# Kernel optimization log

Hardware: AMD Instinct MI355X
Metric: run time of the kernel (lower is better)

The kernel has to match this reference:

```python
"""Hybrid diffusion / flow-matching backbone: DEPTH layers with parallel head groups.

Each layer applies an adaLN-modulated RMSNorm, then ONE combined input projection whose
columns are split among three token mixers running side by side on the same normalised input:
  A) differential attention (6 heads, 2-D axial rotary),
  B) chunked spatial-gating MLP (gMLP style, 4 channel groups, 128-position chunks, bidirectional),
  C) multi-head latent attention (6 heads, low-rank q / kv compression, decoupled 2-D rotary key).
Head-group outputs are concatenated and sent through ONE output projection, gated residual add,
then an adaLN-modulated RMSNorm + squared-ReLU MLP, gated residual add.
Context tokens are an un-noised prefix through the same weights, modulated by c_ctx; they read
only context, latent tokens read context + latent in one softmax. Final RMSNorm on the latent stream.

Inputs: x (BATCH, SEQ, D_MODEL), c (BATCH, D_MODEL), ctx (BATCH, CTX_LEN, D_MODEL), c_ctx (D_MODEL,),
plus per-layer parameters stacked on a leading DEPTH axis.
Output: (BATCH, SEQ, D_MODEL) latent stream.
"""
import math
import jax, jax.numpy as jnp
from jax import lax
import numpy as np

D_MODEL = 2048
BATCH = 4
SEQ = 2048
DEPTH = 2

CTX_LEN = 256
GRID_W = 64
Q_BLOCK = 128
EPS = 1e-6
ROPE_THETA = 10000.0

DA_HEADS = 6
DA_QK_DIM = 64
DA_V_DIM = 2 * DA_QK_DIM
DA_WIDTH = DA_HEADS * DA_V_DIM
DA_QK_COLS = DA_HEADS * 2 * DA_QK_DIM
DA_SCALE = DA_QK_DIM ** -0.5

GM_GROUPS = 4
GM_CH = 128
GM_CHUNK = 128
GM_WIDTH = GM_GROUPS * GM_CH

MLA_HEADS = 6
MLA_Q_RANK = 512
MLA_KV_RANK = 512
MLA_NOPE = 128
MLA_ROPE = 64
MLA_V = 128
MLA_WIDTH = MLA_HEADS * MLA_V
MLA_SCALE = (MLA_NOPE + MLA_ROPE) ** -0.5

ROT_DIM = 64
MIX_WIDTH = DA_WIDTH + GM_WIDTH + MLA_WIDTH
IN_SIZES = (DA_QK_COLS, DA_QK_COLS, DA_WIDTH, GM_WIDTH, GM_WIDTH, MLA_Q_RANK, MLA_KV_RANK, MLA_ROPE)
IN_COLS = sum(IN_SIZES)
D_FF = 4 * D_MODEL


def rms_norm(x, g):
    xf = x.astype(jnp.float32)
    y = xf * lax.rsqrt(jnp.mean(xf * xf, axis=-1, keepdims=True) + EPS)
    return (y * g.astype(jnp.float32)).astype(x.dtype)


def modulate(h, shift, scale):
    return h * (1.0 + scale) + shift


def axial_rope_tables(rows):
    row = jnp.repeat(jnp.arange(rows, dtype=jnp.float32), GRID_W)
    col = jnp.tile(jnp.arange(GRID_W, dtype=jnp.float32), rows)
    n_f = ROT_DIM // 4
    inv = ROPE_THETA ** (-jnp.arange(n_f, dtype=jnp.float32) / n_f)
    ang = jnp.concatenate([row[:, None] * inv, col[:, None] * inv], axis=-1)
    return jnp.cos(ang), jnp.sin(ang)


def apply_rope(x, cos, sin):
    extra = x.ndim - 3
    cs = cos.reshape(cos.shape[:1] + (1,) * extra + cos.shape[1:]).astype(x.dtype)
    sn = sin.reshape(sin.shape[:1] + (1,) * extra + sin.shape[1:]).astype(x.dtype)
    xp = x.reshape(x.shape[:-1] + (x.shape[-1] // 2, 2))
    x0, x1 = xp[..., 0], xp[..., 1]
    return jnp.stack([x0 * cs - x1 * sn, x0 * sn + x1 * cs], axis=-1).reshape(x.shape)


def split_in(z):
    offs = [int(o) for o in np.cumsum(IN_SIZES)[:-1]]
    return jnp.split(z, offs, axis=-1)


def over_query_blocks(fn, *qs):
    b, n = qs[0].shape[:2]
    nb = n // Q_BLOCK
    blocks = tuple(jnp.moveaxis(q.reshape((b, nb, Q_BLOCK) + q.shape[2:]), 1, 0) for q in qs)
    out = lax.map(lambda blk: fn(*blk), blocks)
    out = jnp.moveaxis(out, 0, 1)
    return out.reshape((b, n) + out.shape[3:])


def diff_attention(q, k, v, lam, scale):
    s = jnp.einsum('bqhcd,bkhcd->bhcqk', q, k).astype(jnp.float32) * scale
    p = jax.nn.softmax(s, axis=-1)
    w = p[:, :, 0] - lam * p[:, :, 1]
    return jnp.einsum('bhqk,bkhd->bqhd', w.astype(v.dtype), v)


def mla_attention(q_nope, q_rope, k_nope, k_rope, v, scale):
    s = (jnp.einsum('bqhd,bkhd->bhqk', q_nope, k_nope)
         + jnp.einsum('bqhr,bkr->bhqk', q_rope, k_rope)).astype(jnp.float32) * scale
    p = jax.nn.softmax(s, axis=-1).astype(v.dtype)
    return jnp.einsum('bhqk,bkhd->bqhd', p, v)


def chunk_spatial_gating(u, v, w_spatial, b_spatial):
    b, n = u.shape[:2]
    vb = v.reshape(b, n // GM_CHUNK, GM_CHUNK, GM_GROUPS, GM_CH)
    mixed = jnp.einsum('gpq,bmqgc->bmpgc', w_spatial, vb) + b_spatial.T[None, None, :, :, None]
    return (u * mixed.reshape(b, n, GM_GROUPS, GM_CH)).reshape(b, n, GM_WIDTH)


def keys_values(z, g_mla_kv, w_mla_ukv, rope):
    b, n, _ = z.shape
    _, k, v, _, _, _, ckv, kr = split_in(z)
    k = k.reshape(b, n, DA_HEADS, 2, DA_QK_DIM)
    v = v.reshape(b, n, DA_HEADS, DA_V_DIM)
    kv = (rms_norm(ckv, g_mla_kv) @ w_mla_ukv).reshape(b, n, MLA_HEADS, MLA_NOPE + MLA_V)
    k_nope, v_mla = kv[..., :MLA_NOPE], kv[..., MLA_NOPE:]
    if rope is not None:
        cos, sin = rope
        k = apply_rope(k, cos, sin)
        kr = apply_rope(kr, cos, sin)
    return k, v, k_nope, kr, v_mla


def queries_and_gating(z, g_gm_v, w_spatial, b_spatial, g_mla_q, w_mla_uq, rope):
    b, n, _ = z.shape
    q, _, _, gu, gv, cq, _, _ = split_in(z)
    q = q.reshape(b, n, DA_HEADS, 2, DA_QK_DIM)
    qm = (rms_norm(cq, g_mla_q) @ w_mla_uq).reshape(b, n, MLA_HEADS, MLA_NOPE + MLA_ROPE)
    q_nope, q_rope = qm[..., :MLA_NOPE], qm[..., MLA_NOPE:]
    if rope is not None:
        cos, sin = rope
        q = apply_rope(q, cos, sin)
        q_rope = apply_rope(q_rope, cos, sin)
    u = jax.nn.gelu(gu, approximate=False).reshape(b, n, GM_GROUPS, GM_CH)
    v = rms_norm(jax.nn.gelu(gv, approximate=False).reshape(b, n, GM_GROUPS, GM_CH), g_gm_v)
    gated = chunk_spatial_gating(u, v, w_spatial, b_spatial)
    return q, q_nope, q_rope, gated


def diff_head_out(o, g_da_sub, lam_init):
    b, n = o.shape[:2]
    return (rms_norm(o, g_da_sub) * (1.0 - lam_init)).reshape(b, n, DA_WIDTH)


def sq_relu_mlp(h, w_fc1, w_fc2):
    return jnp.square(jax.nn.relu(h @ w_fc1)) @ w_fc2


def setup_inputs(seed: int = 0) -> dict:
    key = jax.random.key(seed)
    ks = jax.random.split(key, 25)
    f32 = jnp.float32

    def nrm(k, shape, scale):
        return jax.random.normal(k, shape, f32) * scale

    def gain(k, shape):
        return 1.0 + 0.02 * jax.random.normal(k, shape, f32)

    return {
        'x': nrm(ks[0], (BATCH, SEQ, D_MODEL), 1.0),
        'c': nrm(ks[1], (BATCH, D_MODEL), 1.0),
        'ctx': nrm(ks[2], (BATCH, CTX_LEN, D_MODEL), 1.0),
        'c_ctx': nrm(ks[3], (D_MODEL,), 1.0),
        'w_mod': nrm(ks[4], (DEPTH, D_MODEL, 6 * D_MODEL), 0.5 * D_MODEL ** -0.5),
        'b_mod': nrm(ks[5], (DEPTH, 6 * D_MODEL), 0.01),
        'g_norm_mix': gain(ks[6], (DEPTH, D_MODEL)),
        'g_norm_mlp': gain(ks[7], (DEPTH, D_MODEL)),
        'w_in': nrm(ks[8], (DEPTH, D_MODEL, IN_COLS), D_MODEL ** -0.5),
        'lam_q1': nrm(ks[9], (DEPTH, DA_QK_DIM), 0.1),
        'lam_k1': nrm(ks[10], (DEPTH, DA_QK_DIM), 0.1),
        'lam_q2': nrm(ks[11], (DEPTH, DA_QK_DIM), 0.1),
        'lam_k2': nrm(ks[12], (DEPTH, DA_QK_DIM), 0.1),
        'g_da_sub': gain(ks[13], (DEPTH, DA_V_DIM)),
        'g_gm_v': gain(ks[14], (DEPTH, GM_GROUPS, GM_CH)),
        'w_spatial': nrm(ks[15], (DEPTH, GM_GROUPS, GM_CHUNK, GM_CHUNK), GM_CHUNK ** -0.5),
        'b_spatial': gain(ks[16], (DEPTH, GM_GROUPS, GM_CHUNK)),
        'g_mla_q': gain(ks[17], (DEPTH, MLA_Q_RANK)),
        'w_mla_uq': nrm(ks[18], (DEPTH, MLA_Q_RANK, MLA_HEADS * (MLA_NOPE + MLA_ROPE)), MLA_Q_RANK ** -0.5),
        'g_mla_kv': gain(ks[19], (DEPTH, MLA_KV_RANK)),
        'w_mla_ukv': nrm(ks[20], (DEPTH, MLA_KV_RANK, MLA_HEADS * (MLA_NOPE + MLA_V)), MLA_KV_RANK ** -0.5),
        'w_out': nrm(ks[21], (DEPTH, MIX_WIDTH, D_MODEL), MIX_WIDTH ** -0.5),
        'w_fc1': nrm(ks[22], (DEPTH, D_MODEL, D_FF), D_MODEL ** -0.5),
        'w_fc2': nrm(ks[23], (DEPTH, D_FF, D_MODEL), D_FF ** -0.5),
        'g_final': gain(ks[24], (D_MODEL,)),
    }


def reference(x, c, ctx, c_ctx, w_mod, b_mod, g_norm_mix, g_norm_mlp, w_in,
              lam_q1, lam_k1, lam_q2, lam_k2, g_da_sub, g_gm_v, w_spatial, b_spatial,
              g_mla_q, w_mla_uq, g_mla_kv, w_mla_ukv, w_out, w_fc1, w_fc2, g_final):
    n = x.shape[1]
    rows = n // GRID_W
    rope = axial_rope_tables(rows)
    xc = ctx
    sc_lat = jax.nn.silu(c)
    sc_ctx = jax.nn.silu(c_ctx)

    for l in range(DEPTH):
        update_ctx = l < DEPTH - 1
        lam_init = 0.8 - 0.6 * math.exp(-0.3 * l)
        f32 = jnp.float32
        lam = (jnp.exp(jnp.sum(lam_q1[l].astype(f32) * lam_k1[l].astype(f32)))
               - jnp.exp(jnp.sum(lam_q2[l].astype(f32) * lam_k2[l].astype(f32))) + lam_init)

        mod = sc_lat @ w_mod[l] + b_mod[l]
        mod_c = sc_ctx @ w_mod[l] + b_mod[l]
        sh1, sc1, gt1, sh2, sc2, gt2 = jnp.split(mod[:, None, :], 6, axis=-1)
        csh1, csc1, cgt1, csh2, csc2, cgt2 = jnp.split(mod_c, 6, axis=-1)

        h = modulate(rms_norm(x, g_norm_mix[l]), sh1, sc1)
        hc = modulate(rms_norm(xc, g_norm_mix[l]), csh1, csc1)
        z = h @ w_in[l]
        zc = hc @ w_in[l]

        k, v, kn, kr, vm = keys_values(z, g_mla_kv[l], w_mla_ukv[l], rope)
        kc, vc, knc, krc, vmc = keys_values(zc, g_mla_kv[l], w_mla_ukv[l], None)
        q, qn, qr, gated = queries_and_gating(z, g_gm_v[l], w_spatial[l], b_spatial[l],
                                              g_mla_q[l], w_mla_uq[l], rope)

        k_all = jnp.concatenate([kc, k], axis=1)
        v_all = jnp.concatenate([vc, v], axis=1)
        kn_all = jnp.concatenate([knc, kn], axis=1)
        kr_all = jnp.concatenate([krc, kr], axis=1)
        vm_all = jnp.concatenate([vmc, vm], axis=1)
        o_da = over_query_blocks(lambda qb: diff_attention(qb, k_all, v_all, lam, DA_SCALE), q)
        o_mla = over_query_blocks(
            lambda qnb, qrb: mla_attention(qnb, qrb, kn_all, kr_all, vm_all, MLA_SCALE), qn, qr)
        heads = jnp.concatenate([diff_head_out(o_da, g_da_sub[l], lam_init), gated,
                                 o_mla.reshape(o_mla.shape[0], n, MLA_WIDTH)], axis=-1)
        x = x + gt1 * (heads @ w_out[l])

        h2 = modulate(rms_norm(x, g_norm_mlp[l]), sh2, sc2)
        x = x + gt2 * sq_relu_mlp(h2, w_fc1[l], w_fc2[l])

        if update_ctx:
            qc, qnc, qrc, gated_c = queries_and_gating(zc, g_gm_v[l], w_spatial[l], b_spatial[l],
                                                       g_mla_q[l], w_mla_uq[l], None)
            o_da_c = diff_attention(qc, kc, vc, lam, DA_SCALE)
            o_mla_c = mla_attention(qnc, qrc, knc, krc, vmc, MLA_SCALE)
            heads_c = jnp.concatenate([diff_head_out(o_da_c, g_da_sub[l], lam_init), gated_c,
                                       o_mla_c.reshape(o_mla_c.shape[0], CTX_LEN, MLA_WIDTH)], axis=-1)
            xc = xc + cgt1 * (heads_c @ w_out[l])
            h2c = modulate(rms_norm(xc, g_norm_mlp[l]), csh2, csc2)
            xc = xc + cgt2 * sq_relu_mlp(h2c, w_fc1[l], w_fc2[l])

    return rms_norm(x, g_final)
```

## Files before the change

kernel.hip:

```cpp
#include <hip/hip_runtime.h>
#include <hip/hip_cooperative_groups.h>
#include <cstdio>
#include <cstdint>
namespace cg = cooperative_groups;
namespace pg8 {
#define PG8_LAS __attribute__((address_space(3)))
typedef unsigned short bf16_t;
typedef short bf16x8 __attribute__((ext_vector_type(8)));
typedef float f32x4 __attribute__((ext_vector_type(4)));
typedef unsigned u32x4 __attribute__((ext_vector_type(4)));
constexpr int BM = 256, BK = 64, HALF = 128, HTB = HALF * BK * 2  , STAGE_BYTES = 8 * HTB, NXCD = 8, WGM = 8;

__host__ __device__ __forceinline__ int lds_byte(int r, int c) { const int st = (r >> 4) * 2 + (c >> 5), rr = r & 15, cc = c & 31, ob = rr * 64 + cc * 2; return st * 1024 + (ob ^ (((ob >> 9) & 1) << 5)); }
__host__ __device__ __forceinline__ void stage_rc(int b, int& R, int& C) { const int st = b / 1024, sb = b % 1024, swz = sb ^ (((sb >> 9) & 1) << 5); R = (st >> 1) * 16 + swz / 64; C = (st & 1) * 32 + (swz % 64) / 2; }
__host__ __device__ __forceinline__ int perm32(int rho) { const int n = rho >> 4, i = rho & 15; return 8 * (i >> 2) + 4 * n + (i & 3); }

struct Unit { int pm, pn, k0, ks; };
struct Gemm { const bf16_t* A; const bf16_t* Bt; int M, N, K, ld; };

__device__ __forceinline__ unsigned cvt_pk_bf16(float lo, float hi) { unsigned r; asm volatile("v_cvt_pk_bf16_f32 %0, %1, %2" : "=v"(r) : "v"(lo), "v"(hi)); return r; }
typedef float f32x2 __attribute__((ext_vector_type(2)));
__device__ __forceinline__ f32x2 gelu_pk(f32x2 v) {
    const f32x2 av = __builtin_elementwise_abs(v), d = av * 0.2316418882f + 1.0f;
    f32x2 t; t.x = __builtin_amdgcn_rcpf(d.x); t.y = __builtin_amdgcn_rcpf(d.y);
// ... 448 lines not shown
                        if (lat && i >= 128) { const int j0 = (i - 128) >> 1; rope8(v0, v1, ropetab, j0 < 16 ? prow : pcol, j0 & 15); }
                        *(u32x4*)((bf16*)(ws + WS_QMLA) + (size_t)row * 1152 + col) = pack8(v0, v1);
                    }
                }
            }
    }
};
struct EpiResid {
    static constexpr bool PERM = true, AFTER_DRAIN = false;
    unsigned char* ws; const float* xin; const float* cin; const float* gate; bool from_inputs;
    __device__ __forceinline__ void operator()(const f32x4 (&acc)[2][2][4][2], const pg8::Unit& u, int wr, int wc, int fr, int fq) const {
        const int b = u.pm / 9; const bool isctx = (u.pm - b * 9) == 0; const int bsel = isctx ? 4 : b;
        const float* gp = gate + (size_t)bsel * MODW + u.pn * 256 + wc * 32 + 8 * fq;
        f32x4 g[2][2];
#pragma unroll
        for (int bj = 0; bj < 2; ++bj) { g[bj][0] = *(const f32x4*)(gp + bj * 128); g[bj][1] = *(const f32x4*)(gp + bj * 128 + 4); }
#pragma unroll
        for (int ai = 0; ai < 2; ++ai)
#pragma unroll
            for (int m = 0; m < 4; ++m) {
                const int row = u.pm * 256 + ai * 128 + wr * 64 + m * 16 + fr; const int rr = row - b * TOK;
                const float* bp = from_inputs ? (isctx ? cin + (size_t)(b * CTX + rr) * DM : xin + (size_t)(b * SEQ + rr - CTX) * DM) : (const float*)(ws + WS_XW) + (size_t)row * DM;
                float* op = (float*)(ws + WS_XW) + (size_t)row * DM;
#pragma unroll
                for (int bj = 0; bj < 2; ++bj) { const int c = u.pn * 256 + bj * 128 + wc * 32 + 8 * fq;
                    const f32x4 b0 = *(const f32x4*)(bp + c), b1 = *(const f32x4*)(bp + c + 4);
                    *(f32x4*)(op + c) = b0 + g[bj][0] * acc[ai][bj][m][0]; *(f32x4*)(op + c + 4) = b1 + g[bj][1] * acc[ai][bj][m][1]; }
            }
    }
};
struct EpiSlab {
    static constexpr bool PERM = true, AFTER_DRAIN = false;
    float* slab; const float* gate;
    __device__ __forceinline__ void operator()(const f32x4 (&acc)[2][2][4][2], const pg8::Unit& u, int wr, int wc, int fr, int fq) const {
        const int b = u.pm / 9; const float* gp = gate + u.pn * 256 + wc * 32 + 8 * fq;
        f32x4 g[2][2];
#pragma unroll
        for (int bj = 0; bj < 2; ++bj) { g[bj][0] = *(const f32x4*)(gp + bj * 128); g[bj][1] = *(const f32x4*)(gp + bj * 128 + 4); }
#pragma unroll
        for (int ai = 0; ai < 2; ++ai)
#pragma unroll
            for (int m = 0; m < 4; ++m) {
                const int crow_ = b * CTX + ai * 128 + wr * 64 + m * 16 + fr;
                float* op = slab + ((size_t)u.ks * 1024 + crow_) * DM + u.pn * 256 + wc * 32 + 8 * fq;
#pragma unroll
                for (int bj = 0; bj < 2; ++bj) { *(f32x4*)(op + bj * 128) = g[bj][0] * acc[ai][bj][m][0]; *(f32x4*)(op + bj * 128 + 4) = g[bj][1] * acc[ai][bj][m][1]; }
            }
    }
};
struct EpiFc1 {
    static constexpr bool PERM = true, AFTER_DRAIN = false;
    unsigned char* ws;
    __device__ __forceinline__ void operator()(const f32x4 (&acc)[2][2][4][2], const pg8::Unit& u, int wr, int wc, int fr, int fq) const {
#pragma unroll
        for (int ai = 0; ai < 2; ++ai)
#pragma unroll
            for (int m = 0; m < 4; ++m) {
                const int row = u.pm * 256 + ai * 128 + wr * 64 + m * 16 + fr;
#pragma unroll
                for (int bj = 0; bj < 2; ++bj) { const int c = u.pn * 256 + bj * 128 + wc * 32 + 8 * fq;
                    f32x4 v0 = __builtin_elementwise_max(acc[ai][bj][m][0], (f32x4){0.f, 0.f, 0.f, 0.f}), v1 = __builtin_elementwise_max(acc[ai][bj][m][1], (f32x4){0.f, 0.f, 0.f, 0.f});
                    *(u32x4*)((bf16*)(ws + WS_ACT) + (size_t)row * FF + c) = pack8(v0 * v0, v1 * v1); }
            }
    }
};
#define XB_TMO      128
#define XB_XCNT(j)  (256  + 64 * (j))
#define XB_XSUB(j)  (1280 + 64 * (j))
#define XB_XGEN(j)  (2304 + 64 * (j))
#define XB_TOP      3328
#define XB_TOPGEN   3392
#define XCD_BAR_WORDS 3456
#define XB_SPIN_CAP (1u << 18)

__device__ __forceinline__ unsigned xb_ld(unsigned* p)              { return __hip_atomic_load(p, __ATOMIC_RELAXED, __HIP_MEMORY_SCOPE_AGENT); }
__device__ __forceinline__ unsigned xb_add(unsigned* p, unsigned v) { return __hip_atomic_fetch_add(p, v, __ATOMIC_RELAXED, __HIP_MEMORY_SCOPE_AGENT); }
__device__ __forceinline__ unsigned xb_xcc_id() { return (unsigned)__builtin_amdgcn_s_getreg((3 << 11) | 20) & 0xFu; }
#define XB_SPIN(cond, bar) do { unsigned _sp = 0; while (cond) { __builtin_amdgcn_s_sleep(1); \
    if ((++_sp & 255u) == 0u) { if (xb_ld(&(bar)[XB_TMO])) break; if (_sp > XB_SPIN_CAP) { atomicAdd(&(bar)[XB_TMO], 1u); break; } } } } while (0)

struct XcdBarrier {
    unsigned* bar; unsigned x;
    volatile LAS unsigned* st;
};

__device__ __forceinline__ XcdBarrier xcd_barrier_post(unsigned* bar, volatile LAS unsigned* st) {
    XcdBarrier b; b.bar = bar; b.x = xb_xcc_id(); b.st = st;
    if (threadIdx.x == 0) (void)xb_add(&bar[XB_XCNT(b.x)], 1u);
    return b;
}
__device__ __forceinline__ void xcd_barrier_complete(unsigned* bar, unsigned x, unsigned& nloc, unsigned& nx) {
    const unsigned G = gridDim.x * gridDim.y * gridDim.z;
    unsigned sum, cnt, mine, sp = 0u;
    for (;;) {
        sum = 0u; cnt = 0u; mine = 0u;
#pragma unroll
        for (unsigned j = 0; j < 16; ++j) { const unsigned c = xb_ld(&bar[XB_XCNT(j)]); sum += c; cnt += (c > 0u) ? 1u : 0u; mine = (j == x) ? c : mine; }
        if (sum == G) break;
        __builtin_amdgcn_s_sleep(1);
        if ((++sp & 255u) == 0u) { if (xb_ld(&bar[XB_TMO])) break; if (sp > XB_SPIN_CAP) { atomicAdd(&bar[XB_TMO], 1u); break; } }
    }
    nloc = mine > 0u ? mine : 1u; nx = cnt > 0u ? cnt : 1u;
}

__device__ __forceinline__ void xcd_barrier(const XcdBarrier& b) {
    asm volatile("s_waitcnt vmcnt(0)" ::: "memory");
    __syncthreads();
    if (threadIdx.x == 0) {
        unsigned* bar = b.bar;
        __builtin_amdgcn_s_waitcnt(0);
        unsigned nloc = b.st[0], nx = b.st[1];
        if (nloc == 0u) { xcd_barrier_complete(bar, b.x, nloc, nx); b.st[0] = nloc; b.st[1] = nx; }
        const unsigned old = xb_add(&bar[XB_XSUB(b.x)], 1u);
        const unsigned gen = old / nloc;
        if (old + 1u == (gen + 1u) * nloc) {
            __builtin_amdgcn_fence(__ATOMIC_RELEASE, "agent");
            asm volatile("s_waitcnt vmcnt(0)" ::: "memory");
            const unsigned og = xb_add(&bar[XB_TOP], 1u);
            const unsigned tg = og / nx;
            if (og + 1u == (tg + 1u) * nx) xb_add(&bar[XB_TOPGEN], 1u);
            else XB_SPIN(xb_ld(&bar[XB_TOPGEN]) == tg, bar);
            __builtin_amdgcn_fence(__ATOMIC_ACQUIRE, "agent");
            xb_add(&bar[XB_XGEN(b.x)], 1u);
            asm volatile("s_waitcnt vmcnt(0)" ::: "memory");
        } else {
            XB_SPIN(xb_ld(&bar[XB_XGEN(b.x)]) == gen, bar);
            __builtin_amdgcn_fence(__ATOMIC_ACQUIRE, "agent");
            asm volatile("s_waitcnt vmcnt(0)" ::: "memory");
        }
    }
    __syncthreads();
}

namespace att {
#define SBAR() __builtin_amdgcn_sched_barrier(0)
constexpr int V_TILE = 64 * 128 * 2, K_OFF = 2 * V_TILE, K_TILE_MAX = 64 * 192 * 2, WS_OFF = K_OFF + 2 * K_TILE_MAX;
constexpr float THR = 6.0f;
__device__ __forceinline__ int crow(int r, int hi) { return (r & 3) + 8 * (r >> 2) + 4 * hi; }
__device__ __forceinline__ int v_st(int k, int c) { const int kk = (k & ~0xC) | ((k & 4) << 1) | ((k & 8) >> 1); return ((kk >> 3) * 4 + (c >> 5)) * 512 + ((kk & 7) * 32 + (c & 31)) * 2; }
__device__ __forceinline__ int v_rd_base(int lane) { return ((lane & 3) << 3) | (((lane >> 2) & 3) << 6) | (((lane >> 4) & 1) << 5) | (((lane >> 5) & 1) << 8); }
constexpr int v_rd_off(int d0, int ks, int half) { return d0 * 512 + ks * 4096 + half * 2048; }
template <int OFF> __device__ __forceinline__ s16x4 tr_read(int vb) { s16x4 r; asm volatile("ds_read_b64_tr_b16 %0, %1 offset:%2" : "=&v"(r) : "v"(vb), "i"(OFF) : "memory"); return r; }
template <int D0> __device__ __forceinline__ void pv_one(f32x16& od, int vb, bf16x8 pa0, bf16x8 pa1, bf16x8 pa2, bf16x8 pa3) {
    const s16x4 l0 = tr_read<v_rd_off(D0, 0, 0)>(vb), h0 = tr_read<v_rd_off(D0, 0, 1)>(vb), l1 = tr_read<v_rd_off(D0, 1, 0)>(vb), h1 = tr_read<v_rd_off(D0, 1, 1)>(vb);
    const s16x4 l2 = tr_read<v_rd_off(D0, 2, 0)>(vb), h2 = tr_read<v_rd_off(D0, 2, 1)>(vb), l3 = tr_read<v_rd_off(D0, 3, 0)>(vb), h3 = tr_read<v_rd_off(D0, 3, 1)>(vb);
    asm volatile("s_waitcnt lgkmcnt(0)" ::: "memory"); SBAR();
#define PK(L, H) (bf16x8){L[0], L[1], L[2], L[3], H[0], H[1], H[2], H[3]}
    od = __builtin_amdgcn_mfma_f32_32x32x16_bf16(pa0, PK(l0, h0), od, 0, 0, 0);
    od = __builtin_amdgcn_mfma_f32_32x32x16_bf16(pa1, PK(l1, h1), od, 0, 0, 0);
    od = __builtin_amdgcn_mfma_f32_32x32x16_bf16(pa2, PK(l2, h2), od, 0, 0, 0);
    od = __builtin_amdgcn_mfma_f32_32x32x16_bf16(pa3, PK(l3, h3), od, 0, 0, 0);
#undef PK
}
template <int DQK> __device__ __forceinline__ int k_off(int r, int c) { return r * (DQK * 2) + ((c ^ ((r >> 1) & 7)) << 4); }

template <int DQK>
__device__ __forceinline__ void attn_pass(f32x16 (&o)[4], const bf16* __restrict__ Qw, int ldq, const bf16* __restrict__ Kb, int ldk, const bf16* __restrict__ Vb, int ldv, int NT, LAS unsigned char* lds) {
    constexpr int KT = 64 * DQK * 2, NKC = DQK / 8, NKS = (64 * NKC) / NTHR, ND = DQK / 16;
    int tid_ = threadIdx.x; asm volatile("" : "+v"(tid_)); const int tid = tid_, wid = tid >> 6, lane = tid & 63, r32 = lane & 31, hi = lane >> 5;
    LAS unsigned char* V_lds = lds; LAS unsigned char* K_lds = lds + K_OFF;
    LAS float* wsf = (LAS float*)(lds + WS_OFF) + wid * 64;
    bf16x8 qr[ND];
#pragma unroll
    for (int d0 = 0; d0 < ND; ++d0) qr[d0] = *(const bf16x8*)(Qw + (size_t)r32 * ldq + d0 * 16 + hi * 8);
    int kgo[NKS], klo[NKS];
#pragma unroll
    for (int i = 0; i < NKS; ++i) { const int idx = tid + NTHR * i, r = idx / NKC, c = idx - r * NKC; kgo[i] = r * ldk + c * 8; klo[i] = k_off<DQK>(r, c); }
    const int sr = tid >> 4, sc = (tid & 15) * 8, vst0 = v_st(sr, sc), vst1 = v_st(32 + sr, sc);
    const int vb0 = (int)(uintptr_t)V_lds + v_rd_base(lane);
    bf16x8 ksA[NKS], vsA0, vsA1, ksB[NKS], vsB0, vsB1;
#define SLOAD(S, k0) do { _Pragma("unroll") for (int i_ = 0; i_ < NKS; ++i_) ks##S[i_] = *(const bf16x8*)(Kb + (size_t)(k0) * ldk + kgo[i_]); \
        vs##S##0 = *(const bf16x8*)(Vb + (size_t)((k0) + sr) * ldv + sc); vs##S##1 = *(const bf16x8*)(Vb + (size_t)((k0) + 32 + sr) * ldv + sc); } while (0)
#define SWRITE(S, buf) do { _Pragma("unroll") for (int i_ = 0; i_ < NKS; ++i_) *(LAS bf16x8*)(K_lds + (buf) * KT + klo[i_]) = ks##S[i_]; \
        *(LAS bf16x8*)(V_lds + (buf) * V_TILE + vst0) = vs##S##0; *(LAS bf16x8*)(V_lds + (buf) * V_TILE + vst1) = vs##S##1; } while (0)
    float m_reg = -1e30f, l_reg = 0.f;
#pragma unroll
    for (int d = 0; d < 4; ++d) o[d] = f32x16{};
#define TILE(buf) do { \
        f32x16 p0 = f32x16{}, p1 = f32x16{}; \
        { const LAS unsigned char* Kt = K_lds + (buf) * KT; \
          _Pragma("unroll") for (int d0 = 0; d0 < ND; ++d0) { \
              const bf16x8 b0 = *(const LAS bf16x8*)(Kt + k_off<DQK>(r32, 2 * d0 + hi)), b1 = *(const LAS bf16x8*)(Kt + k_off<DQK>(32 + r32, 2 * d0 + hi)); \
              p0 = __builtin_amdgcn_mfma_f32_32x32x16_bf16(b0, qr[d0], p0, 0, 0, 0); \
              p1 = __builtin_amdgcn_mfma_f32_32x32x16_bf16(b1, qr[d0], p1, 0, 0, 0); } } \
        float pmax = p0[0]; \
        _Pragma("unroll") for (int r = 1; r < 16; ++r) pmax = fmaxf(pmax, p0[r]); \
        _Pragma("unroll") for (int r = 0; r < 16; ++r) pmax = fmaxf(pmax, p1[r]); \
        { auto rr = __builtin_amdgcn_permlane32_swap(__float_as_uint(pmax), __float_as_uint(pmax), false, false); pmax = fmaxf(__uint_as_float(rr[0]), __uint_as_float(rr[1])); } \
        float alpha = 1.f; \
        if (!__all(pmax - m_reg <= THR)) { const float mn = fmaxf(m_reg, pmax); alpha = __builtin_amdgcn_exp2f(m_reg - mn); m_reg = mn; \
            if (hi == 0) wsf[r32] = alpha; asm volatile("s_waitcnt lgkmcnt(0)" ::: "memory"); \
            _Pragma("unroll") for (int r = 0; r < 16; ++r) { const float a = wsf[crow(r, hi)]; \
                _Pragma("unroll") for (int d = 0; d < 4; ++d) o[d][r] *= a; } \
            asm volatile("s_waitcnt lgkmcnt(0)" ::: "memory"); } \
        float ps = 0.f; \
        _Pragma("unroll") for (int r = 0; r < 16; ++r) { p0[r] = __builtin_amdgcn_exp2f(p0[r] - m_reg); p1[r] = __builtin_amdgcn_exp2f(p1[r] - m_reg); ps += p0[r] + p1[r]; } \
        { auto rr = __builtin_amdgcn_permlane32_swap(__float_as_uint(ps), __float_as_uint(ps), false, false); ps = __uint_as_float(rr[0]) + __uint_as_float(rr[1]); } \
        l_reg = l_reg * alpha + ps; \
        bf16x8 pa0, pa1, pa2, pa3; \
        PK4(p0, 0, pa0); PK4(p0, 8, pa1); PK4(p1, 0, pa2); PK4(p1, 8, pa3); \
        SBAR(); \
        { const int vb = vb0 + (buf) * V_TILE; \
          pv_one<0>(o[0], vb, pa0, pa1, pa2, pa3); pv_one<1>(o[1], vb, pa0, pa1, pa2, pa3); pv_one<2>(o[2], vb, pa0, pa1, pa2, pa3); pv_one<3>(o[3], vb, pa0, pa1, pa2, pa3); } \
    } while (0)
#define PK4(P, BASE, OUT) do { unsigned a0 = cvtpk(P[BASE + 0], P[BASE + 1]), a1 = cvtpk(P[BASE + 2], P[BASE + 3]); \
        unsigned b0 = cvtpk(P[BASE + 4], P[BASE + 5]), b1 = cvtpk(P[BASE + 6], P[BASE + 7]); \
        auto r0 = __builtin_amdgcn_permlane32_swap(a0, b0, false, false); auto r1 = __builtin_amdgcn_permlane32_swap(a1, b1, false, false); \
        u32x4 w = {r0[0], r1[0], r0[1], r1[1]}; OUT = __builtin_bit_cast(bf16x8, w); } while (0)
    if constexpr (DQK == 64) {
    SLOAD(A, 0); SLOAD(B, 64); SWRITE(A, 0); __syncthreads();
    for (int j = 0; j < NT; j += 2) {
        if (j + 2 < NT) SLOAD(A, (j + 2) * 64);
        TILE(0);
        SWRITE(B, 1);
        __syncthreads();
        if (j + 3 < NT) SLOAD(B, (j + 3) * 64);
        TILE(1);
        if (j + 2 < NT) SWRITE(A, 0);
        __syncthreads();
    }
    } else {
    SLOAD(A, 0); SWRITE(A, 0); __syncthreads();
    for (int j = 0; j < NT; j += 2) {
        SLOAD(A, (j + 1) * 64);
        TILE(0);
        SWRITE(A, 1);
        __syncthreads();
        if (j + 2 < NT) SLOAD(A, (j + 2) * 64);
        TILE(1);
        if (j + 2 < NT) SWRITE(A, 0);
        __syncthreads();
    }
    }
#undef PK4
#undef TILE
    if (hi == 0) wsf[32 + r32] = l_reg; asm volatile("s_waitcnt lgkmcnt(0)" ::: "memory");
#pragma unroll
    for (int r = 0; r < 16; ++r) { const float rl = 1.0f / wsf[32 + crow(r, hi)];
#pragma unroll
        for (int d = 0; d < 4; ++d) o[d][r] *= rl; }
    asm volatile("s_waitcnt lgkmcnt(0)" ::: "memory");
#undef SLOAD
#undef SWRITE
}


__device__ __forceinline__ void store_o(const f32x16 (&o)[4], const float (&rs)[16], const float (&gcol)[4], bf16* dst, int ld, LAS unsigned char* lds, int wid, int lane) {
    const int r32 = lane & 31, hi = lane >> 5;
    LAS unsigned short* stg = (LAS unsigned short*)(lds + wid * 8192);
#pragma unroll
    for (int d = 0; d < 4; ++d)
#pragma unroll
        for (int r = 0; r < 16; ++r) stg[crow(r, hi) * 128 + d * 32 + r32] = (unsigned short)(cvtpk(o[d][r] * rs[r] * gcol[d], 0.f) & 0xffffu);
    asm volatile("s_waitcnt lgkmcnt(0)" ::: "memory");
    bf16* p = dst + (size_t)(lane >> 4) * ld + (lane & 15) * 8;
#pragma unroll
    for (int i = 0; i < 8; ++i) { const u32x4 v = *(const LAS u32x4*)(stg + (i * 4 + (lane >> 4)) * 128 + (lane & 15) * 8); *(u32x4*)p = v; p += 4 * (size_t)ld; asm volatile("" : "+v"(p)); }
}

__device__ __forceinline__ void da_unit(const Args& A, const Frame& F, int l, int q0, int k0, int NT, int h) {
    int tid_ = threadIdx.x; asm volatile("" : "+v"(tid_)); const int tid = tid_, wid = tid >> 6, lane = tid & 63, r32 = lane & 31, hi = lane >> 5;
    const bf16* Q = WSP(bf16, WS_QDA); const bf16* K = WSP(bf16, WS_KDA); const bf16* V = WSP(bf16, WS_VDA);
    float* stash = WSP(float, WS_STASH) + ((size_t)blockIdx.x * NTHR + tid) * 64;
    const float lam = WSP(float, WS_SCAL)[l]; const float lam_init = 0.8f - 0.6f * expf(-0.3f * (float)l);
    f32x16 o[4];
    attn_pass<64>(o, Q + (size_t)(q0 + wid * 32) * 768 + (2 * h) * 64, 768, K + (size_t)k0 * 768 + (2 * h) * 64, 768, V + (size_t)k0 * 768 + h * 128, 768, NT, F.lds);
#pragma unroll
    for (int d = 0; d < 4; ++d)
#pragma unroll
        for (int r = 0; r < 16; r += 4) *(f32x4*)(stash + d * 16 + r) = (f32x4){o[d][r], o[d][r + 1], o[d][r + 2], o[d][r + 3]};
    attn_pass<64>(o, Q + (size_t)(q0 + wid * 32) * 768 + (2 * h + 1) * 64, 768, K + (size_t)k0 * 768 + (2 * h + 1) * 64, 768, V + (size_t)k0 * 768 + h * 128, 768, NT, F.lds);
    float ss[16];
#pragma unroll
    for (int r = 0; r < 16; ++r) ss[r] = 0.f;
#pragma unroll
    for (int d = 0; d < 4; ++d) {
#pragma unroll
        for (int r = 0; r < 16; r += 4) { const f32x4 s4 = *(const f32x4*)(stash + d * 16 + r);
#pragma unroll
            for (int e = 0; e < 4; ++e) { const float v = s4[e] - lam * o[d][r + e]; o[d][r + e] = v; ss[r + e] += v * v; } }
        asm volatile("" ::: "memory"); SBAR(); }
#pragma unroll
    for (int r = 0; r < 16; ++r) { float s = ss[r]; s += __shfl_xor(s, 1); s += __shfl_xor(s, 2); s += __shfl_xor(s, 4); s += __shfl_xor(s, 8); s += __shfl_xor(s, 16);
        ss[r] = (1.0f / sqrtf(s * (1.f / 128.f) + EPS)) * (1.f - lam_init); }
    const float* gs = inp<I_GDASUB>() + l * 128;
    float gcol[4];
#pragma unroll
    for (int d = 0; d < 4; ++d) gcol[d] = gs[d * 32 + r32];
    store_o(o, ss, gcol, WSP(bf16, WS_HEADS) + (size_t)(q0 + wid * 32) * DM + h * 128, DM, F.lds, wid, lane);
    __syncthreads();
}
__device__ __forceinline__ void mla_unit(const Args& A, const Frame& F, int q0, int k0, int NT, int h) {
    int tid_ = threadIdx.x; asm volatile("" : "+v"(tid_)); const int tid = tid_, wid = tid >> 6, lane = tid & 63, r32 = lane & 31, hi = lane >> 5;
    f32x16 o[4];
    attn_pass<192>(o, WSP(bf16, WS_QMLA) + (size_t)(q0 + wid * 32) * 1152 + h * 192, 1152, WSP(bf16, WS_KMLA) + (size_t)k0 * 1152 + h * 192, 1152, WSP(bf16, WS_VMLA) + (size_t)k0 * 768 + h * 128, 768, NT, F.lds);
    float rs[16], gcol[4];
#pragma unroll
    for (int r = 0; r < 16; ++r) rs[r] = 1.f;
#pragma unroll
    for (int d = 0; d < 4; ++d) gcol[d] = 1.f;
    store_o(o, rs, gcol, WSP(bf16, WS_HEADS) + (size_t)(q0 + wid * 32) * DM + 1280 + h * 128, DM, F.lds, wid, lane);
    __syncthreads();
}
__device__ __forceinline__ void attn_phase(const Args& A, const Frame& F, int l, bool with_ctx, int which = 3) {
    const int nun = with_ctx ? 432 : 384;
    for (int un = F.vcu; un < nun; un += F.G) {
        if (un < 384) { const int v = un < 192 ? un : un - 192; const int bh = v >> 3, qb = v & 7, b = bh / 6, h = bh - b * 6;

#ifndef NO_DA
            if (un < 192 && (which & 1)) da_unit(A, F, l, b * TOK + CTX + qb * 256, b * TOK, 36, h);
#endif
#ifndef NO_MLA
            if (un >= 192 && (which & 2)) mla_unit(A, F, b * TOK + CTX + qb * 256, b * TOK, 36, h);
#endif
        }
        else { const int v = un < 408 ? un - 384 : un - 408; const int b = v / 6, h = v - b * 6;

#ifndef NO_DA
            if (un < 408 && (which & 1)) da_unit(A, F, l, b * TOK, b * TOK, 4, h);
#endif
#ifndef NO_MLA
            if (un >= 408 && (which & 2)) mla_unit(A, F, b * TOK, b * TOK, 4, h);
#endif
        }
    }
}

__device__ __forceinline__ void gate_unit(const Args& A, const Frame& F, int l, int ch, int g) {
    int tid_ = threadIdx.x; asm volatile("" : "+v"(tid_)); const int tid = tid_, wid = tid >> 6, lane = tid & 63, r32 = lane & 31, hi = lane >> 5;
    const int r0 = ch * 128;
    LAS unsigned char* img = F.lds;
    { const int sc = (tid & 15) * 8; const float* gain = inp<I_GGMV>() + (l * 4 + g) * 128 + sc; const f32x4 g0 = *(const f32x4*)gain, g1 = *(const f32x4*)(gain + 4);
#pragma unroll
      for (int i = 0; i < 4; ++i) { const int q = (tid >> 4) + 32 * i, row = r0 + q;
          const float* src = WSP(float, WS_GV) + (size_t)row * 512 + g * 128 + sc; const f32x4 a = *(const f32x4*)src, b = *(const f32x4*)(src + 4);
          const f32x4 sq = *(const f32x4*)(WSP(float, WS_GVSS) + (size_t)row * 16 + g * 4); const float rs = 1.0f / sqrtf(((sq[0] + sq[1]) + (sq[2] + sq[3])) * (1.f / 128.f) + EPS);
          *(LAS u32x4*)(img + (q >> 6) * V_TILE + v_st(q & 63, sc)) = pack8(a * rs * g0, b * rs * g1); } }
    __syncthreads();
    const int pb = wid & 3, chh = wid >> 2;
    const bf16* Wsg = WSP(bf16, WS_WSP) + ((size_t)(l * 4 + g) * 128 + pb * 32 + r32) * 128 + hi * 8;
    f32x16 acc0 = f32x16{}, acc1 = f32x16{};
    const int vb0 = (int)(uintptr_t)img + v_rd_base(lane);
#pragma unroll
    for (int t = 0; t < 2; ++t) {
        const bf16x8 a0 = *(const bf16x8*)(Wsg + t * 64), a1 = *(const bf16x8*)(Wsg + t * 64 + 16), a2 = *(const bf16x8*)(Wsg + t * 64 + 32), a3 = *(const bf16x8*)(Wsg + t * 64 + 48);
        const int vb = vb0 + t * V_TILE;
        if (chh == 0) { pv_one<0>(acc0, vb, a0, a1, a2, a3); pv_one<1>(acc1, vb, a0, a1, a2, a3); }
        else          { pv_one<2>(acc0, vb, a0, a1, a2, a3); pv_one<3>(acc1, vb, a0, a1, a2, a3); }
    }
    const float* bs = inp<I_BSP>() + (l * 4 + g) * 128 + pb * 32;
    LAS float* mix = (LAS float*)(F.lds + 2 * V_TILE);
#pragma unroll
    for (int r = 0; r < 16; ++r) { const int p = crow(r, hi); const float bias = bs[p]; LAS float* mp = mix + (pb * 32 + p) * 128 + chh * 64 + r32; mp[0] = acc0[r] + bias; mp[32] = acc1[r] + bias; }
    __syncthreads();
    { const int sc = (tid & 15) * 8; const float* up = WSP(float, WS_U) + (size_t)(r0 + (tid >> 4)) * 512 + g * 128 + sc; bf16* hp = WSP(bf16, WS_HEADS) + (size_t)(r0 + (tid >> 4)) * DM + 768 + g * 128 + sc;
#pragma unroll
      for (int i = 0; i < 4; ++i) { const LAS float* mp = mix + ((tid >> 4) + 32 * i) * 128 + sc; const f32x4 m0 = *(const LAS f32x4*)mp, m1 = *(const LAS f32x4*)(mp + 4);
          const f32x4 u0 = *(const f32x4*)up, u1 = *(const f32x4*)(up + 4); *(u32x4*)hp = pack8(u0 * m0, u1 * m1);
          up += 32 * 512; hp += 32 * (size_t)DM; asm volatile("" : "+v"(up), "+v"(hp)); } }
    __syncthreads();
}
#undef SBAR
}

#ifndef MK_SPLIT
#define MK_SPLIT 0
#endif
constexpr int PH_PER_LAYER = 8, PH_FINAL = 2 + PH_PER_LAYER * DEPTH, N_PHASES = PH_FINAL + 1;

__global__ void __launch_bounds__(NTHR, 2) fwd_kernel(Args args) {
    extern __shared__ __attribute__((aligned(16))) unsigned char lds_raw[];
    cg::grid_group grid = cg::this_grid();
    Frame F;
    F.lds = (LAS unsigned char*)lds_raw;
    F.G = gridDim.x; { const int bx = blockIdx.x; F.vcu = (F.G % 8 == 0) ? (bx % 8) * (F.G / 8) + bx / 8 : bx; }
    const Args& A = args;
    F.out = args.out; F.ws = args.ws;
    const int lo = args.ph_lo, hi = args.ph_hi;
#ifndef PH_MASK
#define PH_MASK 0x7ff
#endif
#define PHM(j) (((PH_MASK) >> (j)) & 1)
#ifndef RPT_MASK
#define RPT_MASK 0
#endif
#define NREP(j) ((((RPT_MASK) >> (j)) & 1) ? 2 : 1)
#define IN(k) (lo <= (k) && (k) < hi)
#define SEAM(k) do { if (IN(k) && IN((k) + 1)) xcd_barrier(xb); } while (0)
    const float* ropetab = WSP(float, WS_ROPE);
    volatile LAS unsigned* MISC = (volatile LAS unsigned*)(F.lds + 131072);
    if (threadIdx.x < 64) MISC[threadIdx.x] = 0u;
    unsigned* barw = (unsigned*)(F.ws + WS_BAR);
    if (blockIdx.x == 0) for (int i = threadIdx.x; i < XCD_BAR_WORDS; i += NTHR) barw[i] = 0u;
    __syncthreads();
    XcdBarrier xb; xb.bar = barw; xb.x = 0; xb.st = MISC + 8;

    for (int rep_ = 0; rep_ < NREP(0); ++rep_) { if (rep_) xcd_barrier(xb); if (PHM(0) && IN(0)) { p0_prologue(A, F); } }
    if (IN(0) && IN(1)) { grid.sync(); }
    xb = xcd_barrier_post(barw, MISC + 8);
    for (int rep_ = 0; rep_ < NREP(1); ++rep_) { if (rep_) xcd_barrier(xb); if (PHM(1) && IN(1)) { p0b_modreduce(A, F); } } SEAM(1);

    for (int l = 0; l < DEPTH; ++l) {
        const int pb = 2 + PH_PER_LAYER * l; const bool last = (l == DEPTH - 1); const bool first = (l == 0);
        const float* modl = WSP(float, WS_MOD) + (size_t)l * 5 * MODW;
        for (int rep_ = 0; rep_ < NREP(2); ++rep_) { if (rep_) xcd_barrier(xb); if (PHM(2) && IN(pb + 0)) { norm_phase(A, F, l, first ? 1 : 0, inp<I_GMIX>() + l * DM, 0, first ? nullptr : WSP(float, WS_SLAB), false); } } SEAM(pb + 0);
        for (int rep_ = 0; rep_ < NREP(3); ++rep_) { if (rep_) xcd_barrier(xb); if (PHM(3) && IN(pb + 1)) {
            pg8::Gemm g{WSP(bf16, WS_HN), WSP(bf16, WS_WIN) + (size_t)l * NZP * DM, M, NZP, DM, DM}; TileOrder S; S.init(NZP, F.G, (int)blockIdx.x, 0);
            EpiZ E{F.ws, ropetab};
            pg8::gemm_phase<EpiZ, TileOrder, true, true>(F.lds, g, S, E);
        } } SEAM(pb + 1);
        for (int rep_ = 0; rep_ < NREP(4); ++rep_) { if (rep_) xcd_barrier(xb); if (PHM(4) && IN(pb + 2)) {
            { pg8::Gemm g{WSP(bf16, WS_CKV), WSP(bf16, WS_WUKV) + (size_t)l * NUKV * RANK, M, NUKV, RANK, RANK}; TileOrder S; S.init(NUKV, F.G, (int)blockIdx.x, 0);
              EpiKV E{F.ws}; pg8::gemm_phase<EpiKV, TileOrder, true, true>(F.lds, g, S, E); }
            { pg8::Gemm g{WSP(bf16, WS_CQ), WSP(bf16, WS_WUQ) + (size_t)l * NUQP * RANK, M, NUQP, RANK, RANK}; TileOrder S; S.init(NUQP, F.G, (int)blockIdx.x, last ? 1 : 0);
              EpiQ E{F.ws, ropetab}; pg8::gemm_phase<EpiQ, TileOrder, true, true>(F.lds, g, S, E); }
            for (int un = F.vcu; un < 72 * 4; un += F.G) { const int ch = un >> 2, g = un & 3; if (last && (ch % 18) < 2) continue; att::gate_unit(A, F, l, ch, g); }
        } } SEAM(pb + 2);
        for (int rep_ = 0; rep_ < NREP(5); ++rep_) { if (rep_) xcd_barrier(xb); if (PHM(5) && IN(pb + 3)) {
#ifdef ATT_RPT_WHICH
            att::attn_phase(A, F, l, !last, rep_ ? ATT_RPT_WHICH : 3);
#else
            att::attn_phase(A, F, l, !last);
#endif
        } } SEAM(pb + 3);
        for (int rep_ = 0; rep_ < NREP(6); ++rep_) { if (rep_) xcd_barrier(xb); if (PHM(6) && IN(pb + 4)) {
            { pg8::Gemm g{WSP(bf16, WS_HEADS), WSP(bf16, WS_WOUT) + (size_t)l * DM * DM, M, DM, DM, DM}; TileOrder S; S.init(DM, F.G, (int)blockIdx.x, 1);
              EpiResid E{F.ws, inp<I_X>(), inp<I_CTX>(), modl + 2 * DM, first};
              pg8::gemm_phase<EpiResid, TileOrder, true, true>(F.lds, g, S, E); }
            if (!last) {
              pg8::Gemm g{WSP(bf16, WS_HEADS), WSP(bf16, WS_WOUT) + (size_t)l * DM * DM, M, DM, DM / 8, DM}; TileOrder S; S.init(DM, F.G, (int)blockIdx.x, 3, 8, DM / 8);
              EpiSlab E{WSP(float, WS_SLAB), modl + 4 * MODW + 2 * DM};
              pg8::gemm_phase<EpiSlab, TileOrder, true, true>(F.lds, g, S, E); }
        } } SEAM(pb + 4);
        for (int rep_ = 0; rep_ < NREP(7); ++rep_) { if (rep_) xcd_barrier(xb); if (PHM(7) && IN(pb + 5)) { norm_phase(A, F, l, first ? 2 : 0, inp<I_GMLP>() + l * DM, 3 * DM, last ? nullptr : WSP(float, WS_SLAB), last); } } SEAM(pb + 5);
        for (int rep_ = 0; rep_ < NREP(8); ++rep_) { if (rep_) xcd_barrier(xb); if (PHM(8) && IN(pb + 6)) {
            pg8::Gemm g{WSP(bf16, WS_HN), WSP(bf16, WS_WFC1) + (size_t)l * FF * DM, M, FF, DM, DM}; TileOrder S; S.init(FF, F.G, (int)blockIdx.x, last ? 1 : 0);
            EpiFc1 E{F.ws};
            pg8::gemm_phase<EpiFc1, TileOrder, true, true>(F.lds, g, S, E);
        } } SEAM(pb + 6);
        for (int rep_ = 0; rep_ < NREP(9); ++rep_) { if (rep_) xcd_barrier(xb); if (PHM(9) && IN(pb + 7)) {
            { pg8::Gemm g{WSP(bf16, WS_ACT), WSP(bf16, WS_WFC2) + (size_t)l * DM * FF, M, DM, FF, FF}; TileOrder S; S.init(DM, F.G, (int)blockIdx.x, 1);
              EpiResid E{F.ws, inp<I_X>(), inp<I_CTX>(), modl + 5 * DM, false};
              pg8::gemm_phase<EpiResid, TileOrder, true, true>(F.lds, g, S, E); }
            if (!last) {
              pg8::Gemm g{WSP(bf16, WS_ACT), WSP(bf16, WS_WFC2) + (size_t)l * DM * FF, M, DM, FF / 8, FF}; TileOrder S; S.init(DM, F.G, (int)blockIdx.x, 3, 8, FF / 8);
              EpiSlab E{WSP(float, WS_SLAB), modl + 4 * MODW + 5 * DM};
              pg8::gemm_phase<EpiSlab, TileOrder, true, true>(F.lds, g, S, E); }
        } } SEAM(pb + 7);
    }
    for (int rep_ = 0; rep_ < NREP(10); ++rep_) { if (rep_) xcd_barrier(xb); if (PHM(10) && IN(PH_FINAL)) { final_norm_phase(A, F); } }
#undef IN
#undef SEAM
}

extern "C" void kernel_launch(void* const* d_in, const int* in_sizes, int n_in, void* d_out, int out_size, void* d_ws, size_t ws_size, hipStream_t stream) {
    static int grid = 0;
    if (grid == 0) {
        if (n_in != N_IN || ws_size < WS_END || out_size != NB * SEQ * DM) { fprintf(stderr, "kernel_launch: unexpected shapes: n_in %d ws %zu (need %zu) out %d\n", n_in, ws_size, (size_t)WS_END, out_size); grid = -1; return; }
        int dev = 0, cus = 0, per_cu = 0;
        if (hipGetDevice(&dev) != hipSuccess || hipDeviceGetAttribute(&cus, hipDeviceAttributeMultiprocessorCount, dev) != hipSuccess) { fprintf(stderr, "kernel_launch: device query failed\n"); grid = -1; return; }
        if (hipFuncSetAttribute((const void*)fwd_kernel, hipFuncAttributeMaxDynamicSharedMemorySize, LDS_BYTES) != hipSuccess) { fprintf(stderr, "kernel_launch: hipFuncSetAttribute failed\n"); grid = -1; return; }
        if (hipOccupancyMaxActiveBlocksPerMultiprocessor(&per_cu, (const void*)fwd_kernel, NTHR, LDS_BYTES) != hipSuccess || per_cu < 1) { fprintf(stderr, "kernel_launch: occupancy query says %d blocks/CU\n", per_cu); (void)hipGetLastError(); per_cu = 1; }
        grid = cus * per_cu; if (grid > 256) grid = 256;
        grid -= grid % 8;
        fprintf(stderr, "kernel_launch: cus %d per_cu %d grid %d\n", cus, per_cu, grid);
    }
    if (grid <= 0) return;
    Args a{};
    for (int i = 0; i < N_IN; ++i) a.in[i] = (const float*)d_in[i];
    a.out = (float*)d_out; a.ws = (unsigned char*)d_ws;
#if MK_SPLIT
    for (int p = 0; p < N_PHASES; ++p) {
        a.ph_lo = p; a.ph_hi = p + 1; void* kargs[] = {&a};
        hipError_t e = hipLaunchCooperativeKernel((const void*)fwd_kernel, dim3(grid), dim3(NTHR), kargs, LDS_BYTES, stream);
        if (e != hipSuccess) { fprintf(stderr, "kernel_launch: launch of phase %d failed: %s\n", p, hipGetErrorString(e)); break; }
    }
#else
    a.ph_lo = 0; a.ph_hi = N_PHASES; void* kargs[] = {&a};
    hipError_t e = hipLaunchCooperativeKernel((const void*)fwd_kernel, dim3(grid), dim3(NTHR), kargs, LDS_BYTES, stream);
    if (e != hipSuccess) fprintf(stderr, "kernel_launch: cooperative launch failed: %s (grid %d)\n", hipGetErrorString(e), grid);
#endif
}
```

Before: 2.520 ms.

## Overlap differential attention with MLA up-projection and gating via block split

Moves the differential-attention work out of the attention phase into the preceding phase. When the grid is large enough, the first 192 blocks run latent diff-attention while the remaining blocks run the MLA up-projection GEMMs, the gating units and the context diff-attention. This overlaps independent work and shortens the later attention phase to MLA only. It also restructures the 64-dim PV loop to software-pipeline the transposed LDS reads against the MFMAs, and switches K/V global loads to byte offsets with unconditional prefetch so the loop has no branches. The risk is load imbalance between the two block groups, and the redundant tail loads may read tiles that are never used.

```diff
diff --git a/kernel.hip b/kernel.hip
--- a/kernel.hip
+++ b/kernel.hip
@@ -624,6 +624,29 @@
     od = __builtin_amdgcn_mfma_f32_32x32x16_bf16(pa3, PK(l3, h3), od, 0, 0, 0);
 #undef PK
 }
+
+template <int KS> __device__ __forceinline__ void v_read8(int vb, s16x4 (&L)[4], s16x4 (&H)[4]) {
+    L[0] = tr_read<v_rd_off(0, KS, 0)>(vb); H[0] = tr_read<v_rd_off(0, KS, 1)>(vb); L[1] = tr_read<v_rd_off(1, KS, 0)>(vb); H[1] = tr_read<v_rd_off(1, KS, 1)>(vb);
+    L[2] = tr_read<v_rd_off(2, KS, 0)>(vb); H[2] = tr_read<v_rd_off(2, KS, 1)>(vb); L[3] = tr_read<v_rd_off(3, KS, 0)>(vb); H[3] = tr_read<v_rd_off(3, KS, 1)>(vb);
+}
+#define PKV(L, H) (bf16x8){L[0], L[1], L[2], L[3], H[0], H[1], H[2], H[3]}
+__device__ __forceinline__ void pv_mma4(f32x16 (&o)[4], bf16x8 pa, const s16x4 (&L)[4], const s16x4 (&H)[4]) {
+    o[0] = __builtin_amdgcn_mfma_f32_32x32x16_bf16(pa, PKV(L[0], H[0]), o[0], 0, 0, 0);
+    o[1] = __builtin_amdgcn_mfma_f32_32x32x16_bf16(pa, PKV(L[1], H[1]), o[1], 0, 0, 0);
+    o[2] = __builtin_amdgcn_mfma_f32_32x32x16_bf16(pa, PKV(L[2], H[2]), o[2], 0, 0, 0);
+    o[3] = __builtin_amdgcn_mfma_f32_32x32x16_bf16(pa, PKV(L[3], H[3]), o[3], 0, 0, 0);
+}
+__device__ __forceinline__ void pv_all(f32x16 (&o)[4], int vb, bf16x8 pa0, bf16x8 pa1, bf16x8 pa2, bf16x8 pa3) {
+    s16x4 LA[4], HA[4], LB[4], HB[4];
+    v_read8<0>(vb, LA, HA); v_read8<1>(vb, LB, HB);
+    asm volatile("s_waitcnt lgkmcnt(8)" ::: "memory"); SBAR(); pv_mma4(o, pa0, LA, HA); SBAR();
+    v_read8<2>(vb, LA, HA);
+    asm volatile("s_waitcnt lgkmcnt(8)" ::: "memory"); SBAR(); pv_mma4(o, pa1, LB, HB); SBAR();
+    v_read8<3>(vb, LB, HB);
+    asm volatile("s_waitcnt lgkmcnt(8)" ::: "memory"); SBAR(); pv_mma4(o, pa2, LA, HA); SBAR();
+    asm volatile("s_waitcnt lgkmcnt(0)" ::: "memory"); SBAR(); pv_mma4(o, pa3, LB, HB);
+}
+#undef PKV
 template <int DQK> __device__ __forceinline__ int k_off(int r, int c) { return r * (DQK * 2) + ((c ^ ((r >> 1) & 7)) << 4); }
 
 template <int DQK>
@@ -635,14 +658,16 @@
     bf16x8 qr[ND];
 #pragma unroll
     for (int d0 = 0; d0 < ND; ++d0) qr[d0] = *(const bf16x8*)(Qw + (size_t)r32 * ldq + d0 * 16 + hi * 8);
-    int kgo[NKS], klo[NKS];
-#pragma unroll
-    for (int i = 0; i < NKS; ++i) { const int idx = tid + NTHR * i, r = idx / NKC, c = idx - r * NKC; kgo[i] = r * ldk + c * 8; klo[i] = k_off<DQK>(r, c); }
+    unsigned kgo[NKS]; int klo[NKS];
+#pragma unroll
+    for (int i = 0; i < NKS; ++i) { const int idx = tid + NTHR * i, r = idx / NKC, c = idx - r * NKC; kgo[i] = (unsigned)(r * ldk + c * 8) * 2u; klo[i] = k_off<DQK>(r, c); }
     const int sr = tid >> 4, sc = (tid & 15) * 8, vst0 = v_st(sr, sc), vst1 = v_st(32 + sr, sc);
+    const unsigned vgo0 = (unsigned)(sr * ldv + sc) * 2u, vgo1 = (unsigned)((32 + sr) * ldv + sc) * 2u;
     const int vb0 = (int)(uintptr_t)V_lds + v_rd_base(lane);
     bf16x8 ksA[NKS], vsA0, vsA1, ksB[NKS], vsB0, vsB1;
-#define SLOAD(S, k0) do { _Pragma("unroll") for (int i_ = 0; i_ < NKS; ++i_) ks##S[i_] = *(const bf16x8*)(Kb + (size_t)(k0) * ldk + kgo[i_]); \
-        vs##S##0 = *(const bf16x8*)(Vb + (size_t)((k0) + sr) * ldv + sc); vs##S##1 = *(const bf16x8*)(Vb + (size_t)((k0) + 32 + sr) * ldv + sc); } while (0)
+#define SLOAD(S, k0) do { const char* kt_ = (const char*)(Kb + (size_t)(k0) * ldk); const char* vt_ = (const char*)(Vb + (size_t)(k0) * ldv); \
+        _Pragma("unroll") for (int i_ = 0; i_ < NKS; ++i_) ks##S[i_] = *(const bf16x8*)(kt_ + kgo[i_]); \
+        vs##S##0 = *(const bf16x8*)(vt_ + vgo0); vs##S##1 = *(const bf16x8*)(vt_ + vgo1); } while (0)
 #define SWRITE(S, buf) do { _Pragma("unroll") for (int i_ = 0; i_ < NKS; ++i_) *(LAS bf16x8*)(K_lds + (buf) * KT + klo[i_]) = ks##S[i_]; \
         *(LAS bf16x8*)(V_lds + (buf) * V_TILE + vst0) = vs##S##0; *(LAS bf16x8*)(V_lds + (buf) * V_TILE + vst1) = vs##S##1; } while (0)
     float m_reg = -1e30f, l_reg = 0.f;
@@ -673,7 +698,7 @@
         PK4(p0, 0, pa0); PK4(p0, 8, pa1); PK4(p1, 0, pa2); PK4(p1, 8, pa3); \
         SBAR(); \
         { const int vb = vb0 + (buf) * V_TILE; \
-          pv_one<0>(o[0], vb, pa0, pa1, pa2, pa3); pv_one<1>(o[1], vb, pa0, pa1, pa2, pa3); pv_one<2>(o[2], vb, pa0, pa1, pa2, pa3); pv_one<3>(o[3], vb, pa0, pa1, pa2, pa3); } \
+          if constexpr (DQK == 64) pv_all(o, vb, pa0, pa1, pa2, pa3); else { pv_one<0>(o[0], vb, pa0, pa1, pa2, pa3); pv_one<1>(o[1], vb, pa0, pa1, pa2, pa3); pv_one<2>(o[2], vb, pa0, pa1, pa2, pa3); pv_one<3>(o[3], vb, pa0, pa1, pa2, pa3); } } \
     } while (0)
 #define PK4(P, BASE, OUT) do { unsigned a0 = cvtpk(P[BASE + 0], P[BASE + 1]), a1 = cvtpk(P[BASE + 2], P[BASE + 3]); \
         unsigned b0 = cvtpk(P[BASE + 4], P[BASE + 5]), b1 = cvtpk(P[BASE + 6], P[BASE + 7]); \
@@ -682,13 +707,13 @@
     if constexpr (DQK == 64) {
     SLOAD(A, 0); SLOAD(B, 64); SWRITE(A, 0); __syncthreads();
     for (int j = 0; j < NT; j += 2) {
-        if (j + 2 < NT) SLOAD(A, (j + 2) * 64);
+        { const int t2 = (j + 2 < NT) ? j + 2 : NT - 2; SLOAD(A, t2 * 64); }
         TILE(0);
         SWRITE(B, 1);
         __syncthreads();
-        if (j + 3 < NT) SLOAD(B, (j + 3) * 64);
+        { const int t3 = (j + 3 < NT) ? j + 3 : NT - 1; SLOAD(B, t3 * 64); }
         TILE(1);
-        if (j + 2 < NT) SWRITE(A, 0);
+        SWRITE(A, 0);
         __syncthreads();
     }
     } else {
@@ -774,27 +799,13 @@
     store_o(o, rs, gcol, WSP(bf16, WS_HEADS) + (size_t)(q0 + wid * 32) * DM + 1280 + h * 128, DM, F.lds, wid, lane);
     __syncthreads();
 }
-__device__ __forceinline__ void attn_phase(const Args& A, const Frame& F, int l, bool with_ctx, int which = 3) {
-    const int nun = with_ctx ? 432 : 384;
+__device__ __forceinline__ void da_latent(const Args& A, const Frame& F, int l, int v) { const int bh = v >> 3, qb = v & 7, b = bh / 6, h = bh - b * 6; da_unit(A, F, l, b * TOK + CTX + qb * 256, b * TOK, 36, h); }
+__device__ __forceinline__ void da_ctx(const Args& A, const Frame& F, int l, int v) { const int b = v / 6, h = v - b * 6; da_unit(A, F, l, b * TOK, b * TOK, 4, h); }
+__device__ __forceinline__ void mla_phase(const Args& A, const Frame& F, bool with_ctx) {
+    const int nun = with_ctx ? 216 : 192;
     for (int un = F.vcu; un < nun; un += F.G) {
-        if (un < 384) { const int v = un < 192 ? un : un - 192; const int bh = v >> 3, qb = v & 7, b = bh / 6, h = bh - b * 6;
-
-#ifndef NO_DA
-            if (un < 192 && (which & 1)) da_unit(A, F, l, b * TOK + CTX + qb * 256, b * TOK, 36, h);
-#endif
-#ifndef NO_MLA
-            if (un >= 192 && (which & 2)) mla_unit(A, F, b * TOK + CTX + qb * 256, b * TOK, 36, h);
-#endif
-        }
-        else { const int v = un < 408 ? un - 384 : un - 408; const int b = v / 6, h = v - b * 6;
-
-#ifndef NO_DA
-            if (un < 408 && (which & 1)) da_unit(A, F, l, b * TOK, b * TOK, 4, h);
-#endif
-#ifndef NO_MLA
-            if (un >= 408 && (which & 2)) mla_unit(A, F, b * TOK, b * TOK, 4, h);
-#endif
-        }
+        if (un < 192) { const int bh = un >> 3, qb = un & 7, b = bh / 6, h = bh - b * 6; mla_unit(A, F, b * TOK + CTX + qb * 256, b * TOK, 36, h); }
+        else { const int v = un - 192, b = v / 6, h = v - b * 6; mla_unit(A, F, b * TOK, b * TOK, 4, h); }
     }
 }
 
@@ -882,19 +893,19 @@
             pg8::gemm_phase<EpiZ, TileOrder, true, true>(F.lds, g, S, E);
         } } SEAM(pb + 1);
         for (int rep_ = 0; rep_ < NREP(4); ++rep_) { if (rep_) xcd_barrier(xb); if (PHM(4) && IN(pb + 2)) {
-            { pg8::Gemm g{WSP(bf16, WS_CKV), WSP(bf16, WS_WUKV) + (size_t)l * NUKV * RANK, M, NUKV, RANK, RANK}; TileOrder S; S.init(NUKV, F.G, (int)blockIdx.x, 0);
-              EpiKV E{F.ws}; pg8::gemm_phase<EpiKV, TileOrder, true, true>(F.lds, g, S, E); }
-            { pg8::Gemm g{WSP(bf16, WS_CQ), WSP(bf16, WS_WUQ) + (size_t)l * NUQP * RANK, M, NUQP, RANK, RANK}; TileOrder S; S.init(NUQP, F.G, (int)blockIdx.x, last ? 1 : 0);
-              EpiQ E{F.ws, ropetab}; pg8::gemm_phase<EpiQ, TileOrder, true, true>(F.lds, g, S, E); }
-            for (int un = F.vcu; un < 72 * 4; un += F.G) { const int ch = un >> 2, g = un & 3; if (last && (ch % 18) < 2) continue; att::gate_unit(A, F, l, ch, g); }
+            const bool split = F.G >= 200; const int naux = split ? F.G - 192 : F.G, caux = split ? F.vcu - 192 : F.vcu;
+            if (split && F.vcu < 192) { att::da_latent(A, F, l, F.vcu); }
+            else {
+                { pg8::Gemm g{WSP(bf16, WS_CKV), WSP(bf16, WS_WUKV) + (size_t)l * NUKV * RANK, M, NUKV, RANK, RANK}; TileOrder S; S.init(NUKV, naux, caux, 0);
+                  EpiKV E{F.ws}; pg8::gemm_phase<EpiKV, TileOrder, true, true>(F.lds, g, S, E); }
+                { pg8::Gemm g{WSP(bf16, WS_CQ), WSP(bf16, WS_WUQ) + (size_t)l * NUQP * RANK, M, NUQP, RANK, RANK}; TileOrder S; S.init(NUQP, naux, caux, last ? 1 : 0);
+                  EpiQ E{F.ws, ropetab}; pg8::gemm_phase<EpiQ, TileOrder, true, true>(F.lds, g, S, E); }
+                for (int un = caux; un < 72 * 4; un += naux) { const int ch = un >> 2, g = un & 3; if (last && (ch % 18) < 2) continue; att::gate_unit(A, F, l, ch, g); }
+                if (!last) for (int un = caux; un < 24; un += naux) att::da_ctx(A, F, l, un);
+                if (!split) for (int un = caux; un < 192; un += naux) att::da_latent(A, F, l, un);
+            }
         } } SEAM(pb + 2);
-        for (int rep_ = 0; rep_ < NREP(5); ++rep_) { if (rep_) xcd_barrier(xb); if (PHM(5) && IN(pb + 3)) {
-#ifdef ATT_RPT_WHICH
-            att::attn_phase(A, F, l, !last, rep_ ? ATT_RPT_WHICH : 3);
-#else
-            att::attn_phase(A, F, l, !last);
-#endif
-        } } SEAM(pb + 3);
+        for (int rep_ = 0; rep_ < NREP(5); ++rep_) { if (rep_) xcd_barrier(xb); if (PHM(5) && IN(pb + 3)) { att::mla_phase(A, F, !last); } } SEAM(pb + 3);
         for (int rep_ = 0; rep_ < NREP(6); ++rep_) { if (rep_) xcd_barrier(xb); if (PHM(6) && IN(pb + 4)) {
             { pg8::Gemm g{WSP(bf16, WS_HEADS), WSP(bf16, WS_WOUT) + (size_t)l * DM * DM, M, DM, DM, DM}; TileOrder S; S.init(DM, F.G, (int)blockIdx.x, 1);
               EpiResid E{F.ws, inp<I_X>(), inp<I_CTX>(), modl + 2 * DM, first};
```

Measured after the change: 2.448 ms. 2.9% less time.
